# Performance work log

Hardware: AMD Instinct MI355X
Metric: run time of the kernel (lower is better)

Reference implementation:

```python
"""Hybrid bidirectional encoder trunk (Hymba-style parallel head groups).

Each layer:
  h   = RMSNorm_pre(x)
  p   = h @ w_in                      # single combined input projection, columns split among groups
  yc  = short gated conv mixer on p[..., :3*D_CONV]   (8 heads x 64 channels)
  yf  = Re(2-D DFT over (positions, 64 group channels)) on p[..., 3*D_CONV:]  (8 channel groups x 64)
  m   = concat(HeadRMSNorm(yc), HeadRMSNorm(yf)) @ w_out
  x   = x + RMSNorm_post(m)
  f   = relu(RMSNorm_pre2(x) @ w_up)^2 @ w_down
  x   = x + RMSNorm_post2(f)

Inputs:  x_prompt (BATCH, SEQ, D_MODEL), x_sample (DEC_BATCH, DEC_SEQ, D_MODEL), per-layer weights stacked on a leading DEPTH axis.
Outputs: (y_prompt (BATCH, SEQ, D_MODEL), y_sample (DEC_BATCH, DEC_SEQ, D_MODEL)).
"""
import jax, jax.numpy as jnp
from jax import lax

D_MODEL = 1024
BATCH = 2
SEQ = 16384
DEPTH = 4
DEC_BATCH = 8
DEC_SEQ = 8192

D_MIX = D_MODEL
HEAD_DIM = 64
D_CONV = D_MIX // 2
D_FOURIER = D_MIX - D_CONV
N_CONV_HEADS = D_CONV // HEAD_DIM
N_FOURIER_GROUPS = D_FOURIER // HEAD_DIM
CONV_WIDTH = 3
D_FF = 4 * D_MODEL
D_IN_PROJ = 3 * D_CONV + D_FOURIER
EPS = 1e-6


def rms_norm(x, g):
    xf = x.astype(jnp.float32)
    y = xf * lax.rsqrt(jnp.mean(xf * xf, axis=-1, keepdims=True) + EPS)
    return (y * g.astype(jnp.float32)).astype(x.dtype)


def head_rms_norm(u, g, n_heads):
    b, s, d = u.shape
    uf = u.astype(jnp.float32).reshape(b, s, n_heads, d // n_heads)
    uf = uf * lax.rsqrt(jnp.mean(uf * uf, axis=-1, keepdims=True) + EPS)
    return (uf.reshape(b, s, d) * g.astype(jnp.float32)).astype(u.dtype)


def short_conv_mixer(u, conv_w):
    gate_b, gate_c, v = jnp.split(u, 3, axis=-1)
    z = gate_c * v
    zp = jnp.pad(z, ((0, 0), (1, 1), (0, 0)))
    conv = zp[:, :-2] * conv_w[0] + zp[:, 1:-1] * conv_w[1] + zp[:, 2:] * conv_w[2]
    return gate_b * conv


def fourier_mixer(u):
    b, s, d = u.shape
    ug = u.astype(jnp.float32).reshape(b, s, N_FOURIER_GROUPS, HEAD_DIM)
    yg = jnp.fft.fftn(ug, axes=(1, 3), norm="ortho").real
    return yg.reshape(b, s, d).astype(u.dtype)


def encoder_layer(x, g_mix_pre, w_in, conv_w, g_conv_out, g_fourier_out, w_out,
                  g_mix_post, g_mlp_pre, w_up, w_down, g_mlp_post):
    h = rms_norm(x, g_mix_pre)
    p = jnp.einsum("bsd,de->bse", h, w_in)
    yc = short_conv_mixer(p[..., :3 * D_CONV], conv_w)
    yf = fourier_mixer(p[..., 3 * D_CONV:])
    merged = jnp.concatenate(
        [head_rms_norm(yc, g_conv_out, N_CONV_HEADS),
         head_rms_norm(yf, g_fourier_out, N_FOURIER_GROUPS)], axis=-1)
    m = jnp.einsum("bse,ed->bsd", merged, w_out)
    x = x + rms_norm(m, g_mix_post)
    h2 = rms_norm(x, g_mlp_pre)
    a = jax.nn.relu(jnp.einsum("bsd,df->bsf", h2, w_up))
    f = jnp.einsum("bsf,fd->bsd", a * a, w_down)
    return x + rms_norm(f, g_mlp_post)


def run_trunk(x, g_mix_pre, w_in, conv_w, g_conv_out, g_fourier_out, w_out,
              g_mix_post, g_mlp_pre, w_up, w_down, g_mlp_post):
    for l in range(DEPTH):
        x = encoder_layer(x, g_mix_pre[l], w_in[l], conv_w[l], g_conv_out[l],
                          g_fourier_out[l], w_out[l], g_mix_post[l], g_mlp_pre[l],
                          w_up[l], w_down[l], g_mlp_post[l])
    return x


def setup_inputs(seed: int = 0) -> dict:
    key = jax.random.key(seed)
    ks = jax.random.split(key, 13)
    f32 = jnp.float32

    def gain(k, d):
        return 1.0 + 0.05 * jax.random.normal(k, (DEPTH, d), f32)

    return {
        "x_prompt": jax.random.normal(ks[0], (BATCH, SEQ, D_MODEL), f32),
        "x_sample": jax.random.normal(ks[1], (DEC_BATCH, DEC_SEQ, D_MODEL), f32),
        "g_mix_pre": gain(ks[2], D_MODEL),
        "w_in": jax.random.normal(ks[3], (DEPTH, D_MODEL, D_IN_PROJ), f32) * D_MODEL ** -0.5,
        "conv_w": jax.random.normal(ks[4], (DEPTH, CONV_WIDTH, D_CONV), f32) * CONV_WIDTH ** -0.5,
        "g_conv_out": gain(ks[5], D_CONV),
        "g_fourier_out": gain(ks[6], D_FOURIER),
        "w_out": jax.random.normal(ks[7], (DEPTH, D_MIX, D_MODEL), f32) * D_MIX ** -0.5,
        "g_mix_post": gain(ks[8], D_MODEL),
        "g_mlp_pre": gain(ks[9], D_MODEL),
        "w_up": jax.random.normal(ks[10], (DEPTH, D_MODEL, D_FF), f32) * D_MODEL ** -0.5,
        "w_down": jax.random.normal(ks[11], (DEPTH, D_FF, D_MODEL), f32) * D_FF ** -0.5,
        "g_mlp_post": gain(ks[12], D_MODEL),
    }


def reference(x_prompt, x_sample, g_mix_pre, w_in, conv_w, g_conv_out, g_fourier_out,
              w_out, g_mix_post, g_mlp_pre, w_up, w_down, g_mlp_post):
    y_prompt = run_trunk(x_prompt, g_mix_pre, w_in, conv_w, g_conv_out, g_fourier_out,
                         w_out, g_mix_post, g_mlp_pre, w_up, w_down, g_mlp_post)
    y_sample = run_trunk(x_sample, g_mix_pre, w_in, conv_w, g_conv_out, g_fourier_out,
                         w_out, g_mix_post, g_mlp_pre, w_up, w_down, g_mlp_post)
    return (y_prompt, y_sample)
```

## Files before the change

### kernel.hip

```cpp
#include <hip/hip_runtime.h>
#include <hip/hip_cooperative_groups.h>
#include <cstdio>
namespace cg = cooperative_groups;

#define LAS __attribute__((address_space(3)))
typedef unsigned short bf16_t;
typedef short bf16x8 __attribute__((ext_vector_type(8)));
typedef float f32x4 __attribute__((ext_vector_type(4)));
typedef float f32x2 __attribute__((ext_vector_type(2)));
typedef unsigned u32x4 __attribute__((ext_vector_type(4)));
typedef unsigned u32x2 __attribute__((ext_vector_type(2)));

constexpr int D = 1024, DIN = 2048, DFF = 4096, NL = 4;
constexpr int SP = 16384, BP = 2, SS = 8192, BS = 8;
constexpr int TP = BP * SP, TS = BS * SS, T = TP + TS;
constexpr float EPS = 1e-6f;
constexpr int NCH = 2;
constexpr int TCH = T / NCH;

constexpr size_t MiB = (size_t)1 << 20;
constexpr size_t WS_W = 1 * MiB;
constexpr size_t WL_IN = 0, WL_OUT = 4 * MiB, WL_UP = 6 * MiB, WL_DN = 14 * MiB, WL_SZ = 22 * MiB;
constexpr size_t WS_X = WS_W + NL * WL_SZ;
constexpr size_t WS_H = WS_X + (size_t)T * D * 2;
constexpr size_t WS_INTER = WS_H + (size_t)T * D * 2;
constexpr size_t WS_MF = WS_INTER + (size_t)T * 256 * 8;
constexpr size_t WS_RS = WS_MF + (size_t)T * D * 2;
constexpr size_t WS_END = WS_RS + 1 * MiB;

constexpr int LDS_STAGE = 131072, LDS_MISC = LDS_STAGE, LDS_BYTES = LDS_STAGE + 4096;
constexpr int NTHREADS = 512, NWAVES = 8;

struct Params {
    const float* xp; const float* xs; const float* g_mix_pre; const float* w_in; const float* conv_w;
    const float* g_conv_out; const float* g_fourier_out; const float* w_out; const float* g_mix_post;
    const float* g_mlp_pre; const float* w_up; const float* w_down; const float* g_mlp_post;
    float* out; unsigned char* ws;
};

__device__ __forceinline__ unsigned cvt_pk_bf16(float lo, float hi) { unsigned r; asm volatile("v_cvt_pk_bf16_f32 %0, %1, %2" : "=v"(r) : "v"(lo), "v"(hi)); return r; }
__device__ __forceinline__ float bf_lo(unsigned w) { return __uint_as_float(w << 16); }
__device__ __forceinline__ float bf_hi(unsigned w) { return __uint_as_float(w & 0xffff0000u); }
__device__ __forceinline__ float wave_sum(float v) {
#pragma unroll
    for (int o = 1; o < 64; o <<= 1) v += __shfl_xor(v, o);
    return v;
}
__device__ __forceinline__ void load8(const bf16_t* ptr, float (&v)[8]) {
    const u32x4 q = *(const u32x4*)ptr;
    v[0] = bf_lo(q.x); v[1] = bf_hi(q.x); v[2] = bf_lo(q.y); v[3] = bf_hi(q.y); v[4] = bf_lo(q.z); v[5] = bf_hi(q.z); v[6] = bf_lo(q.w); v[7] = bf_hi(q.w);
}

namespace pg8 {
constexpr int BM = 256, BK = 64, HALF = 128, HTB = HALF * BK * 2, STAGE_BYTES = 8 * HTB, NXCD = 8, WGM = 8;
__device__ __forceinline__ int lds_byte(int r, int c) { const int st = (r >> 4) * 2 + (c >> 5), rr = r & 15, cc = c & 31, ob = rr * 64 + cc * 2; return st * 1024 + (ob ^ (((ob >> 9) & 1) << 5)); }
__device__ __forceinline__ void stage_rc(int b, int& R, int& C) { const int st = b / 1024, sb = b % 1024, swz = sb ^ (((sb >> 9) & 1) << 5); R = (st >> 1) * 16 + swz / 64; C = (st & 1) * 32 + (swz % 64) / 2; }
__device__ __forceinline__ int perm32(int rho) { const int n = rho >> 4, i = rho & 15; return 8 * (i >> 2) + 4 * n + (i & 3); }

struct Unit { int pm, pn; };
struct Gemm { const bf16_t* A; const bf16_t* Bt; int M, N, K; };

struct StaticOrder {
    int nM, nN, nwg, G, c;
    __device__ void init(int M, int N, int G_, int c_) { nM = M / BM; nN = N / BM; nwg = nM * nN; G = G_; c = c_; }
    __device__ bool next(int i, Unit& u) const {
        const long L = (long)i * G + c; if (L >= nwg) return false;
        int wgid = (int)L; { const int q = nwg / NXCD, r = nwg % NXCD, xcd = wgid % NXCD, off = wgid / NXCD; wgid = (xcd < r ? xcd * (q + 1) : r * (q + 1) + (xcd - r) * q) + off; }
        const int nig = WGM * nN, gid = wgid / nig, fm = gid * WGM, gsz = (nM - fm) < WGM ? (nM - fm) : WGM;
        u.pm = fm + ((wgid % nig) % gsz); u.pn = (wgid % nig) / gsz; return true;
    }
};

struct EpiBf16 {
    bf16_t* O; int ldc; int act; const float* rs;
    __device__ __forceinline__ void operator()(const f32x4 (&acc)[2][2][4][2], const Unit& u, int wr, int wc, int fr, int fq) const {
        const int row0 = u.pm * BM + wr * 64 + fr; const int col0 = u.pn * BM + wc * 32 + 8 * fq;
#pragma unroll
        for (int ai = 0; ai < 2; ++ai)
#pragma unroll
            for (int m = 0; m < 4; ++m) { bf16_t* rowp = O + (size_t)(row0 + ai * HALF + m * 16) * ldc + col0; const float sc = rs ? rs[row0 + ai * HALF + m * 16] : 1.f;
#pragma unroll
                for (int bj = 0; bj < 2; ++bj) { f32x4 v0 = acc[ai][bj][m][0] * sc, v1 = acc[ai][bj][m][1] * sc;
                    if (act) {
#pragma unroll
                        for (int j = 0; j < 4; ++j) { const float a0 = fmaxf(v0[j], 0.f), a1 = fmaxf(v1[j], 0.f); v0[j] = a0 * a0; v1[j] = a1 * a1; } }
                    u32x4 w; w.x = cvt_pk_bf16(v0[0], v0[1]); w.y = cvt_pk_bf16(v0[2], v0[3]); w.z = cvt_pk_bf16(v1[0], v1[1]); w.w = cvt_pk_bf16(v1[2], v1[3]);
                    *(u32x4*)(rowp + bj * HALF) = w; } }
    }
};

template <class Epi, class Sched>
__device__ __forceinline__ void gemm_phase(LAS unsigned char* lds, const Gemm g, const Sched& S, const Epi& E) {
    int tid_ = threadIdx.x; asm volatile("" : "+v"(tid_));
    const int tid = tid_, wid = __builtin_amdgcn_readfirstlane(tid >> 6), lane = tid & 63, wr = wid >> 2, wc = wid & 3, fr = lane & 15, fq = lane >> 4;
    const int K = g.K, nt = K / BK;
    unsigned voffA[2], voffB[2];
#pragma unroll
    for (int i = 0; i < 2; ++i) { int R, C; stage_rc(tid * 16 + i * 8192, R, C); const int Rb = (R & ~31) + perm32(R & 31);
        voffA[i] = (unsigned)(R * K + C) * 2u; voffB[i] = (unsigned)(Rb * K + C) * 2u; }
    const size_t kstep = (size_t)(BK * 2);
    const size_t hstep = (size_t)HALF * K * 2;
    const size_t tstep = 2 * hstep;
    const unsigned ldsw = (unsigned)wid * 1024u;
    const int aoff = lds_byte(wr * 64 + fr, fq * 8), boff = lds_byte(wc * 32 + fr, fq * 8);
#define PG8_SA(b, h) (((b) * 2 + (h)) * HTB)
#define PG8_SB(b, h) ((4 + (b) * 2 + (h)) * HTB)
#define PG8_STAGE(bufoff, gbase, voff) do { _Pragma("unroll") for (int _i = 0; _i < 2; ++_i) \
        __builtin_amdgcn_global_load_lds((const unsigned*)((const char*)(gbase) + (voff)[_i]), (LAS unsigned*)(lds + (bufoff) + ldsw + _i * 8192), 16, 0, 0); } while (0)
#define PG8_LDA(dst, b, h) do { _Pragma("unroll") for (int m = 0; m < 4; ++m) _Pragma("unroll") for (int k = 0; k < 2; ++k) dst[m][k] = *(const LAS bf16x8*)(lds + PG8_SA(b, h) + aoff + m * 2048 + k * 1024); } while (0)
#define PG8_LDB(dst, b, h) do { _Pragma("unroll") for (int n = 0; n < 2; ++n) _Pragma("unroll") for (int k = 0; k < 2; ++k) dst[n][k] = *(const LAS bf16x8*)(lds + PG8_SB(b, h) + boff + n * 2048 + k * 1024); } while (0)
#define PG8_MMA(ai, bj, At, Bt) do { __builtin_amdgcn_s_setprio(1); _Pragma("unroll") for (int m = 0; m < 4; ++m) _Pragma("unroll") for (int n = 0; n < 2; ++n) _Pragma("unroll") for (int k = 0; k < 2; ++k) \
        acc[ai][bj][m][n] = __builtin_amdgcn_mfma_f32_16x16x32_bf16(Bt[n][k], At[m][k], acc[ai][bj][m][n], 0, 0, 0); __builtin_amdgcn_s_setprio(0); } while (0)
#define PG8_WAIT_V(n) asm volatile("s_waitcnt vmcnt(" #n ")" ::: "memory")
#define PG8_WAIT_L(n) asm volatile("s_waitcnt lgkmcnt(" #n ")" ::: "memory")
#define PG8_BAR __builtin_amdgcn_s_barrier()
#define PG8_SCHED __builtin_amdgcn_sched_barrier(0)
    Unit cur, nxt; int ui = 0;
    if (!S.next(0, cur)) return;
    f32x4 acc[2][2][4][2];
#pragma unroll
    for (int a = 0; a < 2; ++a)
#pragma unroll
        for (int b = 0; b < 2; ++b)
#pragma unroll
            for (int m = 0; m < 4; ++m)
#pragma unroll
                for (int n = 0; n < 2; ++n) acc[a][b][m][n] = (f32x4){0.f, 0.f, 0.f, 0.f};
    bf16x8 At[4][2], B0[2][2], B1[2][2];
    const char* cA = (const char*)g.A + (size_t)cur.pm * tstep; const char* cB = (const char*)g.Bt + (size_t)cur.pn * tstep;
    PG8_STAGE(PG8_SB(0, 0), cB, voffB); PG8_STAGE(PG8_SA(0, 0), cA, voffA); PG8_STAGE(PG8_SB(0, 1), cB + hstep, voffB); PG8_STAGE(PG8_SA(0, 1), cA + hstep, voffA);
    if (wr == 1) PG8_BAR;
    PG8_WAIT_V(4); PG8_BAR;
    PG8_STAGE(PG8_SB(1, 0), cB + kstep, voffB); PG8_STAGE(PG8_SA(1, 0), cA + kstep, voffA); PG8_STAGE(PG8_SB(1, 1), cB + hstep + kstep, voffB);
    PG8_WAIT_V(6); PG8_BAR;
    for (;;) {
        const bool has_next = S.next(ui + 1, nxt);
        const char* nA = has_next ? (const char*)g.A + (size_t)nxt.pm * tstep : cA; const char* nB = has_next ? (const char*)g.Bt + (size_t)nxt.pn * tstep : cB;
        for (int t = 0; t < nt; t += 2) {
            const bool last = (t == nt - 2);
            const char* a1 = cA + (size_t)(t + 1) * kstep;
            const char* a2 = last ? nA : cA + (size_t)(t + 2) * kstep; const char* b2 = last ? nB : cB + (size_t)(t + 2) * kstep;
            const char* a3 = a2 + kstep; const char* b3 = b2 + kstep;
            PG8_LDB(B0, 0, 0); PG8_SCHED; PG8_LDA(At, 0, 0); PG8_STAGE(PG8_SA(1, 1), a1 + hstep, voffA);
            PG8_WAIT_L(8); PG8_BAR; PG8_WAIT_L(0); PG8_MMA(0, 0, At, B0); PG8_BAR; PG8_SCHED;
            PG8_LDB(B1, 0, 1); PG8_STAGE(PG8_SB(0, 0), b2, voffB);
            PG8_BAR; PG8_WAIT_L(0); PG8_MMA(0, 1, At, B1); PG8_BAR;
            PG8_LDA(At, 0, 1); PG8_STAGE(PG8_SA(0, 0), a2, voffA);
            PG8_BAR; PG8_WAIT_L(0); PG8_MMA(1, 0, At, B0); PG8_BAR; PG8_SCHED;
            PG8_STAGE(PG8_SB(0, 1), b2 + hstep, voffB);
            PG8_WAIT_V(6); PG8_BAR; PG8_MMA(1, 1, At, B1); PG8_BAR;
            PG8_LDB(B0, 1, 0); PG8_SCHED; PG8_LDA(At, 1, 0); PG8_STAGE(PG8_SA(0, 1), a2 + hstep, voffA);
            PG8_WAIT_L(8); PG8_BAR; PG8_WAIT_L(0); PG8_MMA(0, 0, At, B0); PG8_BAR; PG8_SCHED;
            PG8_LDB(B1, 1, 1); PG8_STAGE(PG8_SB(1, 0), b3, voffB);
            PG8_BAR; PG8_WAIT_L(0); PG8_MMA(0, 1, At, B1); PG8_BAR;
            PG8_LDA(At, 1, 1); PG8_STAGE(PG8_SA(1, 0), a3, voffA);
            PG8_BAR; PG8_WAIT_L(0); PG8_MMA(1, 0, At, B0); PG8_BAR; PG8_SCHED;
            PG8_STAGE(PG8_SB(1, 1), b3 + hstep, voffB);
            PG8_WAIT_V(6); PG8_BAR; PG8_MMA(1, 1, At, B1); PG8_BAR;
        }
        E(acc, cur, wr, wc, fr, fq);
        if (!has_next) break;
#pragma unroll
        for (int a = 0; a < 2; ++a)
#pragma unroll
            for (int b = 0; b < 2; ++b)
#pragma unroll
                for (int m = 0; m < 4; ++m)
#pragma unroll
                    for (int n = 0; n < 2; ++n) acc[a][b][m][n] = (f32x4){0.f, 0.f, 0.f, 0.f};
        cur = nxt; cA = nA; cB = nB; ++ui;
    }
    PG8_WAIT_V(0);
    if (wr == 0) PG8_BAR;
    PG8_BAR;
#undef PG8_SA
#undef PG8_SB
#undef PG8_STAGE
#undef PG8_LDA
#undef PG8_LDB
#undef PG8_MMA
#undef PG8_WAIT_V
#undef PG8_WAIT_L
#undef PG8_BAR
#undef PG8_SCHED
}
}

__device__ __forceinline__ void p0_transpose_item(const float* W, int K, int ldN, int nblk, bf16_t* WT, const float* gain, LAS float* scr, int item, int lane) {
    const int kb = item / nblk, nb = item % nblk, k0 = 64 * kb, n0 = 32 * nb;
#pragma unroll 8
    for (int i = 0; i < 32; ++i) { const int kk = 2 * i + (lane >> 5); const float gk = gain ? gain[k0 + kk] : 1.f;
        scr[kk * 33 + (lane & 31)] = W[(size_t)(k0 + kk) * ldN + n0 + (lane & 31)] * gk; }
    asm volatile("s_waitcnt lgkmcnt(0)" ::: "memory");
    const int c = lane & 7;
#pragma unroll
    for (int j = 0; j < 4; ++j) { const int n = (lane >> 3) + 8 * j; const LAS float* s = scr + (8 * c) * 33 + n;
        u32x4 o; o.x = cvt_pk_bf16(s[0 * 33], s[1 * 33]); o.y = cvt_pk_bf16(s[2 * 33], s[3 * 33]); o.z = cvt_pk_bf16(s[4 * 33], s[5 * 33]); o.w = cvt_pk_bf16(s[6 * 33], s[7 * 33]);
        *(u32x4*)(WT + (size_t)(n0 + n) * K + k0 + 8 * c) = o; }
    asm volatile("s_waitcnt lgkmcnt(0)" ::: "memory");
}
__device__ __forceinline__ void p0_fold_item(const float* Win  , const float* gpre, bf16_t* WT  , const LAS float* tab, int item, int lane) {
    const int kb = item >> 3, g = item & 7, k = kb * 64 + lane;
    const float gk = gpre[k] * 0.125f;
    const f32x4* src = (const f32x4*)(Win + (size_t)k * DIN + 1536 + g * 64);
    float row[64];
#pragma unroll
    for (int i = 0; i < 16; ++i) { const f32x4 v = src[i]; row[4 * i] = v.x * gk; row[4 * i + 1] = v.y * gk; row[4 * i + 2] = v.z * gk; row[4 * i + 3] = v.w * gk; }
    for (int j = 0; j < 64; ++j) {
        const int cj = (j == 0) ? 0 : (j == 1 ? 32 : (j >> 1)), off = (j >= 2 && (j & 1)) ? 16 : 0;
        float acc = 0.f;
#pragma unroll
        for (int d = 0; d < 64; ++d) acc += row[d] * tab[(cj * d + off) & 63];
        WT[(size_t)(1536 + g * 64 + j) * D + k] = (bf16_t)(cvt_pk_bf16(acc, 0.f) & 0xffffu);
    }
}
__device__ __forceinline__ void x_row_init(const float* xrow, bf16_t* orow, float* rs, int lane) {
    const f32x4* xr = (const f32x4*)xrow + lane;
    f32x4 v[4]; float s = 0.f;
#pragma unroll
    for (int j = 0; j < 4; ++j) { v[j] = xr[64 * j]; s += (v[j].x * v[j].x + v[j].y * v[j].y) + (v[j].z * v[j].z + v[j].w * v[j].w); }
    const float rstd = rsqrtf(wave_sum(s) * (1.f / D) + EPS);
    u32x2* o8 = (u32x2*)orow + lane;
#pragma unroll
    for (int j = 0; j < 4; ++j) { u32x2 w; w.x = cvt_pk_bf16(v[j].x, v[j].y); w.y = cvt_pk_bf16(v[j].z, v[j].w); o8[64 * j] = w; }
    if (lane == 0) *rs = rstd;
}

template <int NR>
__device__ __forceinline__ void row_pass_rows(bf16_t* X, const bf16_t* MF, const float* gain, float* rs, float* outf, int t0, int lane) {
    u32x4 xa[NR][2], ma[NR][2];
#pragma unroll
    for (int r = 0; r < NR; ++r) { const u32x4* xr = (const u32x4*)(X + (size_t)(t0 + r) * D); const u32x4* mr = (const u32x4*)(MF + (size_t)(t0 + r) * D);
        xa[r][0] = xr[lane]; xa[r][1] = xr[64 + lane]; ma[r][0] = mr[lane]; ma[r][1] = mr[64 + lane]; }
    float g[16];
    { const f32x4* g0 = (const f32x4*)(gain + lane * 8); const f32x4* g1 = (const f32x4*)(gain + 512 + lane * 8);
#pragma unroll
      for (int h = 0; h < 2; ++h) { const f32x4 a = g0[h], b = g1[h];
#pragma unroll
        for (int k = 0; k < 4; ++k) { g[4 * h + k] = a[k]; g[8 + 4 * h + k] = b[k]; } } }
#pragma unroll
    for (int r = 0; r < NR; ++r) {
        float x[16], m[16];
#pragma unroll
        for (int h = 0; h < 2; ++h) { const u32x4 xq = xa[r][h], mq = ma[r][h];
            x[8 * h + 0] = bf_lo(xq.x); x[8 * h + 1] = bf_hi(xq.x); x[8 * h + 2] = bf_lo(xq.y); x[8 * h + 3] = bf_hi(xq.y); x[8 * h + 4] = bf_lo(xq.z); x[8 * h + 5] = bf_hi(xq.z); x[8 * h + 6] = bf_lo(xq.w); x[8 * h + 7] = bf_hi(xq.w);
            m[8 * h + 0] = bf_lo(mq.x); m[8 * h + 1] = bf_hi(mq.x); m[8 * h + 2] = bf_lo(mq.y); m[8 * h + 3] = bf_hi(mq.y); m[8 * h + 4] = bf_lo(mq.z); m[8 * h + 5] = bf_hi(mq.z); m[8 * h + 6] = bf_lo(mq.w); m[8 * h + 7] = bf_hi(mq.w); }
        float sm = 0.f;
#pragma unroll
        for (int k = 0; k < 16; ++k) sm += m[k] * m[k];
        const float rm = rsqrtf(wave_sum(sm) * (1.f / D) + EPS);
        float s1 = 0.f;
#pragma unroll
        for (int k = 0; k < 16; ++k) { x[k] = x[k] + m[k] * rm * g[k]; s1 += x[k] * x[k]; }
        if (outf) {
            f32x4* o = (f32x4*)(outf + (size_t)(t0 + r) * D);
            o[lane * 2] = (f32x4){x[0], x[1], x[2], x[3]}; o[lane * 2 + 1] = (f32x4){x[4], x[5], x[6], x[7]};
            o[128 + lane * 2] = (f32x4){x[8], x[9], x[10], x[11]}; o[128 + lane * 2 + 1] = (f32x4){x[12], x[13], x[14], x[15]};
        } else {
            const float r1 = rsqrtf(wave_sum(s1) * (1.f / D) + EPS);
            u32x4* xo = (u32x4*)(X + (size_t)(t0 + r) * D);
            u32x4 w0, w1;
            w0.x = cvt_pk_bf16(x[0], x[1]); w0.y = cvt_pk_bf16(x[2], x[3]); w0.z = cvt_pk_bf16(x[4], x[5]); w0.w = cvt_pk_bf16(x[6], x[7]);
            w1.x = cvt_pk_bf16(x[8], x[9]); w1.y = cvt_pk_bf16(x[10], x[11]); w1.z = cvt_pk_bf16(x[12], x[13]); w1.w = cvt_pk_bf16(x[14], x[15]);
            xo[lane] = w0; xo[64 + lane] = w1;
            if (lane == 0) rs[t0 + r] = r1;
        }
    }
}

__device__ __forceinline__ void conv_wave_item(const bf16_t* p, const float* cw, bf16_t* Hm, int t0, int pos0, int S, int lane) {
    float w0[8], w1[8], w2[8];
    { const f32x4* a = (const f32x4*)(cw + lane * 8); const f32x4* b = (const f32x4*)(cw + 512 + lane * 8); const f32x4* c = (const f32x4*)(cw + 1024 + lane * 8);
#pragma unroll
      for (int h = 0; h < 2; ++h) { const f32x4 va = a[h], vb = b[h], vc = c[h];
#pragma unroll
        for (int k = 0; k < 4; ++k) { w0[4 * h + k] = va[k]; w1[4 * h + k] = vb[k]; w2[4 * h + k] = vc[k]; } } }
    float zp[8], zc[8], zn[8], ga[8], gb[8];
    const bf16_t* base = p + (size_t)t0 * DIN + lane * 8;
    if (pos0 == 0) {
#pragma unroll
        for (int k = 0; k < 8; ++k) zp[k] = 0.f;
    } else { load8(base - DIN + 512, ga); load8(base - DIN + 1024, gb);
#pragma unroll
        for (int k = 0; k < 8; ++k) zp[k] = ga[k] * gb[k]; }
    load8(base + 512, ga); load8(base + 1024, gb);
#pragma unroll
    for (int k = 0; k < 8; ++k) zc[k] = ga[k] * gb[k];
#pragma unroll 4
    for (int i = 0; i < 16; ++i) {
        const bf16_t* r = base + (size_t)i * DIN;
        if (pos0 + i + 1 == S) {
#pragma unroll
            for (int k = 0; k < 8; ++k) zn[k] = 0.f;
        } else { load8(r + DIN + 512, ga); load8(r + DIN + 1024, gb);
#pragma unroll
            for (int k = 0; k < 8; ++k) zn[k] = ga[k] * gb[k]; }
        load8(r, gb);
        float y[8], ss = 0.f;
#pragma unroll
        for (int k = 0; k < 8; ++k) { y[k] = gb[k] * (zp[k] * w0[k] + zc[k] * w1[k] + zn[k] * w2[k]); ss += y[k] * y[k]; }
        ss += __shfl_xor(ss, 1); ss += __shfl_xor(ss, 2); ss += __shfl_xor(ss, 4);
        const float rs = rsqrtf(ss * (1.f / 64.f) + EPS);
        u32x4 o; o.x = cvt_pk_bf16(y[0] * rs, y[1] * rs); o.y = cvt_pk_bf16(y[2] * rs, y[3] * rs); o.z = cvt_pk_bf16(y[4] * rs, y[5] * rs); o.w = cvt_pk_bf16(y[6] * rs, y[7] * rs);
        *(u32x4*)(Hm + (size_t)(t0 + i) * D + lane * 8) = o;
#pragma unroll
        for (int k = 0; k < 8; ++k) { zp[k] = zc[k]; zc[k] = zn[k]; }
    }
}

__device__ __forceinline__ LAS f32x2* fft_stages(LAS f32x2* X, LAS f32x2* Y, const LAS f32x2* tw, int ntile, int log2n, int tid) {
    const int n = 1 << log2n, half = n >> 1, twsh = 7 - log2n;
    const int total = ntile * half * 32;
    for (int st = 0; st < log2n; ++st) {
        const int s = 1 << st;
        for (int idx = tid; idx < total; idx += NTHREADS) {
            const int c = idx & 31, jj = idx >> 5, tile = jj >> (log2n - 1), j = jj & (half - 1);
            const int p = j >> st, base = tile * n * 32;
            const f32x2 a = X[base + j * 32 + c], b = X[base + (j + half) * 32 + c];
            const f32x2 w = tw[(p << st) << twsh];
            const f32x2 sm = a + b, df = a - b;
            const int o = base + (j + s * p) * 32 + c;
            Y[o] = sm;
            Y[o + s * 32] = (f32x2){df.x * w.x - df.y * w.y, df.x * w.y + df.y * w.x};
        }
        __syncthreads();
        LAS f32x2* t = X; X = Y; Y = t;
    }
    return X;
}
__device__ __forceinline__ int seq_base(int bs) { return bs < BP ? bs * SP : TP + (bs - BP) * SS; }

__device__ __forceinline__ void fft_pass1_item(const bf16_t* p, f32x2* inter, LAS unsigned char* lds, const LAS f32x2* tw, int item, int tid) {
    int bs, g, n2, S, log2N2;
    if (item < 2048) { bs = item >> 10; const int r = item & 1023; n2 = r >> 3; g = r & 7; S = SP; log2N2 = 7; }
    else { const int it = item - 2048; bs = BP + (it >> 9); const int r = it & 511; n2 = r >> 3; g = r & 7; S = SS; log2N2 = 6; }
    const int N2 = 1 << log2N2, tb = seq_base(bs);
    LAS f32x2* X = (LAS f32x2*)lds; LAS f32x2* Y = (LAS f32x2*)(lds + 65536);
#pragma unroll
    for (int i = 0; i < 2; ++i) { const int q = tid + NTHREADS * i, row = q >> 3, ch = q & 7;
        const u32x4 v = *(const u32x4*)(p + (size_t)(tb + N2 * row + n2) * DIN + 1536 + g * 64 + ch * 8);
        LAS f32x4* dst = (LAS f32x4*)(X + row * 32 + ch * 4);
        dst[0] = (f32x4){bf_lo(v.x), bf_hi(v.x), bf_lo(v.y), bf_hi(v.y)}; dst[1] = (f32x4){bf_lo(v.z), bf_hi(v.z), bf_lo(v.w), bf_hi(v.w)}; }
    __syncthreads();
    const LAS f32x2* R = fft_stages(X, Y, tw, 1, 7, tid);
    f32x2* ob = inter + (size_t)tb * 256 + (size_t)g * S * 32;
    const float invS = 1.f / (float)S;
#pragma unroll
    for (int i = 0; i < 8; ++i) { const int idx = tid + NTHREADS * i, c = idx & 31, k1 = idx >> 5;
        const f32x2 v = R[k1 * 32 + c];
        float sn, cs; sincospif(-2.0f * (float)(n2 * k1) * invS, &sn, &cs);
        ob[(size_t)(k1 * N2 + n2) * 32 + c] = (f32x2){v.x * cs - v.y * sn, v.x * sn + v.y * cs}; }
    __syncthreads();
}

__device__ __forceinline__ void fft_pass2_item(const f32x2* inter, bf16_t* Hm, LAS unsigned char* lds, const LAS f32x2* tw, int item, int tid) {
    int bs, g, ip, S, log2N2;
    if (item < 1024) { bs = item >> 9; const int r = item & 511; g = r >> 6; ip = r & 63; S = SP; log2N2 = 7; }
    else { const int it = item - 1024; bs = BP + (it >> 9); const int r = it & 511; g = r >> 6; ip = r & 63; S = SS; log2N2 = 6; }
    const int N2 = 1 << log2N2, tb = seq_base(bs);
    const int k1a = ip == 0 ? 0 : ip, k1b = ip == 0 ? 64 : 128 - ip;
    LAS f32x2* X = (LAS f32x2*)lds; LAS f32x2* Y = (LAS f32x2*)(lds + 65536);
    const f32x2* ib = inter + (size_t)tb * 256 + (size_t)g * S * 32;
    const int chunks = N2 * 16;
    for (int idx = tid; idx < 2 * chunks; idx += NTHREADS) { const int h = idx >= chunks, r = idx - h * chunks;
        const f32x4 v = ((const f32x4*)(ib + (size_t)((h ? k1b : k1a) * N2) * 32))[r];
        ((LAS f32x4*)(X + h * N2 * 32))[r] = v; }
    __syncthreads();
    const LAS f32x2* R = fft_stages(X, Y, tw, 2, log2N2, tid);
    LAS bf16_t* Ost = (LAS bf16_t*)((R == X) ? Y : X);
    const float sc = rsqrtf((float)S);
    for (int idx = tid; idx < 2 * N2 * 32; idx += NTHREADS) {
        const int c = idx & 31, tl = idx >> 5, h = tl >> log2N2, k2 = tl & (N2 - 1);
        const int ph = (ip == 0) ? h : 1 - h;
        const int k2p = (ip == 0 && h == 0) ? ((N2 - k2) & (N2 - 1)) : (N2 - 1 - k2);
        const f32x2 own = R[(h * N2 + k2) * 32 + c], par = R[(ph * N2 + k2p) * 32 + c];
        float v1 = (c == 0) ? 0.5f * (own.x + par.x) : own.x, v2 = (c == 0) ? 0.5f * (own.y + par.y) : par.x;
        v1 *= sc; v2 *= sc;
        float ss = v1 * v1 + v2 * v2;
        ss += __shfl_xor(ss, 1); ss += __shfl_xor(ss, 2); ss += __shfl_xor(ss, 4); ss += __shfl_xor(ss, 8); ss += __shfl_xor(ss, 16);
        const float rs = rsqrtf(ss * (1.f / 64.f) + EPS);
        Ost[tl * 64 + c] = (bf16_t)(cvt_pk_bf16(v1 * rs, 0.f) & 0xffffu);
        Ost[tl * 64 + (c == 0 ? 32 : 64 - c)] = (bf16_t)(cvt_pk_bf16(v2 * rs, 0.f) & 0xffffu);
    }
    __syncthreads();
    for (int idx = tid; idx < 2 * N2 * 8; idx += NTHREADS) {
        const int tl = idx >> 3, ch = idx & 7, h = tl >> log2N2, k2 = tl & (N2 - 1);
        const int tok = tb + (h ? k1b : k1a) + 128 * k2;
        *(u32x4*)(Hm + (size_t)tok * D + 512 + g * 64 + ch * 8) = ((const LAS u32x4*)Ost)[idx];
    }
    __syncthreads();
}


#define XB_TMO      128
#define XB_XCNT(j)  (256  + 64 * (j))
#define XB_XSUB(j)  (1280 + 64 * (j))
#define XB_XGEN(j)  (2304 + 64 * (j))
#define XB_TOP      3328
#define XB_TOPGEN   3392
#define XCD_BAR_WORDS 3456
#define XB_SPIN_CAP (1u << 20)
__device__ __forceinline__ unsigned xb_ld(unsigned* p)              { return __hip_atomic_load(p, __ATOMIC_RELAXED, __HIP_MEMORY_SCOPE_AGENT); }
__device__ __forceinline__ unsigned xb_add(unsigned* p, unsigned v) { return __hip_atomic_fetch_add(p, v, __ATOMIC_RELAXED, __HIP_MEMORY_SCOPE_AGENT); }
__device__ __forceinline__ unsigned xb_xcc_id() { return (unsigned)__builtin_amdgcn_s_getreg((3 << 11) | 20) & 0xFu; }
#define XB_SPIN(cond, bar) do { unsigned _sp = 0; while (cond) { __builtin_amdgcn_s_sleep(1); \
    if ((++_sp & 255u) == 0u) { if (xb_ld(&(bar)[XB_TMO])) break; if (_sp > XB_SPIN_CAP) { atomicAdd(&(bar)[XB_TMO], 1u); break; } } } } while (0)
struct XcdBarrier { unsigned* bar; unsigned x; volatile LAS unsigned* st; };
__device__ __forceinline__ XcdBarrier xcd_barrier_post(unsigned* bar, volatile LAS unsigned* st) {
    XcdBarrier b; b.bar = bar; b.x = xb_xcc_id(); b.st = st;
    if (threadIdx.x == 0) (void)xb_add(&bar[XB_XCNT(b.x)], 1u);
    return b;
}
__device__ __forceinline__ void xcd_barrier_complete(unsigned* bar, unsigned x, unsigned& nloc, unsigned& nx) {
    const unsigned G = gridDim.x * gridDim.y * gridDim.z;
    unsigned sum, cnt, mine, sp = 0u;
    for (;;) {
        sum = 0u; cnt = 0u; mine = 0u;
#pragma unroll
        for (unsigned j = 0; j < 16; ++j) { const unsigned c = xb_ld(&bar[XB_XCNT(j)]); sum += c; cnt += (c > 0u) ? 1u : 0u; mine = (j == x) ? c : mine; }
        if (sum == G) break;
        __builtin_amdgcn_s_sleep(1);
        if ((++sp & 255u) == 0u) { if (xb_ld(&bar[XB_TMO])) break; if (sp > XB_SPIN_CAP) { atomicAdd(&bar[XB_TMO], 1u); break; } }
    }
    nloc = mine > 0u ? mine : 1u; nx = cnt > 0u ? cnt : 1u;
}
__device__ __forceinline__ void xcd_barrier(const XcdBarrier& b) {
    asm volatile("s_waitcnt vmcnt(0)" ::: "memory");
    __syncthreads();
    if (threadIdx.x == 0) {
        unsigned* bar = b.bar;
        __builtin_amdgcn_s_waitcnt(0);
        unsigned nloc = b.st[0], nx = b.st[1];
        if (nloc == 0u) { xcd_barrier_complete(bar, b.x, nloc, nx); b.st[0] = nloc; b.st[1] = nx; }
        const unsigned old = xb_add(&bar[XB_XSUB(b.x)], 1u);
        const unsigned gen = old / nloc;
        if (old + 1u == (gen + 1u) * nloc) {
            __builtin_amdgcn_fence(__ATOMIC_RELEASE, "agent");
            asm volatile("s_waitcnt vmcnt(0)" ::: "memory");
            const unsigned og = xb_add(&bar[XB_TOP], 1u);
            const unsigned tg = og / nx;
            if (og + 1u == (tg + 1u) * nx) xb_add(&bar[XB_TOPGEN], 1u);
            else XB_SPIN(xb_ld(&bar[XB_TOPGEN]) == tg, bar);
            __builtin_amdgcn_fence(__ATOMIC_ACQUIRE, "agent");
            xb_add(&bar[XB_XGEN(b.x)], 1u);
            asm volatile("s_waitcnt vmcnt(0)" ::: "memory");
        } else {
            XB_SPIN(xb_ld(&bar[XB_XGEN(b.x)]) == gen, bar);
            __builtin_amdgcn_fence(__ATOMIC_ACQUIRE, "agent");
            asm volatile("s_waitcnt vmcnt(0)" ::: "memory");
        }
    }
    __syncthreads();
}

__global__ void __launch_bounds__(NTHREADS, 2) fwd_megakernel(Params P) {
    extern __shared__ __attribute__((aligned(16))) unsigned char shm[];
    cg::grid_group grid = cg::this_grid();
    LAS unsigned char* lds = (LAS unsigned char*)shm;
    const int G = gridDim.x, bid = blockIdx.x, NGW = G * NWAVES;
#define FRESH() int tid = threadIdx.x; asm volatile("" : "+v"(tid)); const int lane = tid & 63, wave = __builtin_amdgcn_readfirstlane(tid >> 6), gw = bid * NWAVES + wave; (void)lane; (void)gw
#define TAB ((LAS float*)(lds + LDS_MISC))
#define TWD ((LAS f32x2*)(lds + LDS_MISC + 512))
    { FRESH();
      if (tid < 64) { TAB[tid] = cospif((float)tid * (1.f / 32.f)); float sn, cs; sincospif((float)tid * (1.f / 64.f), &sn, &cs); TWD[tid] = (f32x2){cs, -sn}; }
      if (tid < 4) ((volatile LAS unsigned*)(lds + LDS_MISC + 1024))[tid] = 0u; }
    __syncthreads();
    const XcdBarrier xbar = xcd_barrier_post((unsigned*)P.ws, (volatile LAS unsigned*)(lds + LDS_MISC + 1024));
#define GSYNC() xcd_barrier(xbar)

    unsigned char* ws = P.ws;
#define Xb ((bf16_t*)(ws + WS_X))
#define Hb ((bf16_t*)(ws + WS_H))
#define Pb ((bf16_t*)P.out)
#define Ib ((f32x2*)(ws + WS_INTER))
#define MFb ((bf16_t*)(ws + WS_MF))
#define Ab ((bf16_t*)P.out)
#define RSb ((float*)(ws + WS_RS))

    {
        FRESH();
        LAS float* scr = (LAS float*)(lds + wave * 8704);
        constexpr int I_IN = 16 * 48, I_OUT = 16 * 32, I_UP = 16 * 128, I_DN = 64 * 32, I_F = 128, I_L = I_IN + I_OUT + I_UP + I_DN + I_F;
        for (int it = gw; it < NL * I_L; it += NGW) {
            const int l = it / I_L; int r = it % I_L;
            bf16_t* Wl = (bf16_t*)(ws + WS_W + (size_t)l * WL_SZ);
            const float* win = P.w_in + (size_t)l * D * DIN;
            if (r < I_IN) { p0_transpose_item(win, D, DIN, 48, Wl + WL_IN / 2, P.g_mix_pre + l * D, scr, r, lane); continue; } r -= I_IN;
            if (r < I_OUT) {
                const int kb = r / 32; const float* gsrc = kb < 8 ? P.g_conv_out + l * 512 : P.g_fourier_out + l * 512 - 512;
                p0_transpose_item(P.w_out + (size_t)l * D * D, D, D, 32, Wl + WL_OUT / 2, gsrc, scr, r, lane); continue; } r -= I_OUT;
            if (r < I_UP) { p0_transpose_item(P.w_up + (size_t)l * D * DFF, D, DFF, 128, Wl + WL_UP / 2, P.g_mlp_pre + l * D, scr, r, lane); continue; } r -= I_UP;
            if (r < I_DN) { p0_transpose_item(P.w_down + (size_t)l * DFF * D, DFF, D, 32, Wl + WL_DN / 2, nullptr, scr, r, lane); continue; } r -= I_DN;
            p0_fold_item(win, P.g_mix_pre + l * D, Wl + WL_IN / 2, TAB, r, lane);
        }
        for (int t = gw; t < T; t += NGW) x_row_init(t < TP ? P.xp + (size_t)t * D : P.xs + (size_t)(t - TP) * D, Xb + (size_t)t * D, RSb + t, lane);
    }
    grid.sync();

    for (int l = 0; l < NL; ++l) {
        const bf16_t* Wl = (const bf16_t*)(ws + WS_W + (size_t)l * WL_SZ);
        { pg8::Gemm g{Xb, Wl + WL_IN / 2, T, DIN, D}; pg8::StaticOrder S; S.init(T, DIN, G, bid); pg8::EpiBf16 E{Pb, DIN, 0, RSb};
          pg8::gemm_phase(lds, g, S, E); }
        GSYNC();
        {
            FRESH();
            constexpr int NCONV = T / 128, NP1 = 2048 + 4096;
            for (int it = bid; it < NCONV + NP1; it += G) {
                if (it < NCONV) { const int t0 = it * 128 + wave * 16; const int S = t0 < TP ? SP : SS; const int pos0 = t0 < TP ? (t0 & (SP - 1)) : ((t0 - TP) & (SS - 1));
                    conv_wave_item(Pb, P.conv_w + (size_t)l * 3 * 512, Hb, t0, pos0, S, lane); }
                else fft_pass1_item(Pb, Ib, lds, TWD, it - NCONV, tid);
            }
        }
        GSYNC();
        { FRESH();
          for (int it = bid; it < 1024 + 4096; it += G) fft_pass2_item(Ib, Hb, lds, TWD, it, tid); }
        GSYNC();
        { pg8::Gemm g{Hb, Wl + WL_OUT / 2, T, D, D}; pg8::StaticOrder S; S.init(T, D, G, bid); pg8::EpiBf16 E{MFb, D, 0, nullptr};
          pg8::gemm_phase(lds, g, S, E); }
        GSYNC();
        { FRESH();
          for (int t = gw * 4; t < T; t += NGW * 4) row_pass_rows<4>(Xb, MFb, P.g_mix_post + l * D, RSb, nullptr, t, lane); }
        GSYNC();
        for (int ch = 0; ch < NCH; ++ch) {
            { pg8::Gemm g{Xb + (size_t)ch * TCH * D, Wl + WL_UP / 2, TCH, DFF, D}; pg8::StaticOrder S; S.init(TCH, DFF, G, bid); pg8::EpiBf16 E{Ab, DFF, 1, RSb + ch * TCH};
              pg8::gemm_phase(lds, g, S, E); }
            GSYNC();
            { pg8::Gemm g{Ab, Wl + WL_DN / 2, TCH, D, DFF}; pg8::StaticOrder S; S.init(TCH, D, G, bid); pg8::EpiBf16 E{MFb + (size_t)ch * TCH * D, D, 0, nullptr};
              pg8::gemm_phase(lds, g, S, E); }
            GSYNC();
        }
        { FRESH();
          float* outf = (l + 1 < NL) ? nullptr : P.out;
          for (int t = gw * 4; t < T; t += NGW * 4) row_pass_rows<4>(Xb, MFb, P.g_mlp_post + l * D, RSb, outf, t, lane); }
        if (l + 1 < NL) GSYNC();
    }
}

extern "C" void kernel_launch(void* const* d_in, const int* in_sizes, int n_in, void* d_out, int out_size, void* d_ws, size_t ws_size, hipStream_t stream) {
    static int grid_blocks = 0;
    if (grid_blocks == 0) {
        if (n_in != 13 || out_size != T * D || ws_size < WS_END) { fprintf(stderr, "kernel_launch: unexpected shapes (n_in %d, out %d, ws %zu, need %zu)\n", n_in, out_size, ws_size, (size_t)WS_END); grid_blocks = -1; return; }
        int dev = 0, cus = 0, per_cu = 0;
        hipGetDevice(&dev);
        hipDeviceGetAttribute(&cus, hipDeviceAttributeMultiprocessorCount, dev);
        if (hipFuncSetAttribute((const void*)fwd_megakernel, hipFuncAttributeMaxDynamicSharedMemorySize, LDS_BYTES) != hipSuccess) { fprintf(stderr, "kernel_launch: hipFuncSetAttribute failed\n"); grid_blocks = -1; return; }
        hipOccupancyMaxActiveBlocksPerMultiprocessor(&per_cu, (const void*)fwd_megakernel, NTHREADS, LDS_BYTES);
        if (per_cu < 1) { fprintf(stderr, "kernel_launch: occupancy query says %d blocks per CU\n", per_cu); per_cu = 1; }
        grid_blocks = cus * per_cu;
    }
    if (grid_blocks < 0) return;
    Params p{};
    p.xp = (const float*)d_in[0]; p.xs = (const float*)d_in[1]; p.g_mix_pre = (const float*)d_in[2]; p.w_in = (const float*)d_in[3]; p.conv_w = (const float*)d_in[4];
    p.g_conv_out = (const float*)d_in[5]; p.g_fourier_out = (const float*)d_in[6]; p.w_out = (const float*)d_in[7]; p.g_mix_post = (const float*)d_in[8];
    p.g_mlp_pre = (const float*)d_in[9]; p.w_up = (const float*)d_in[10]; p.w_down = (const float*)d_in[11]; p.g_mlp_post = (const float*)d_in[12];
    p.out = (float*)d_out; p.ws = (unsigned char*)d_ws;
    if (hipMemsetAsync(d_ws, 0, 16384, stream) != hipSuccess) { fprintf(stderr, "kernel_launch: memset failed\n"); return; }
    void* args[] = {&p};
    hipError_t e = hipLaunchCooperativeKernel((const void*)fwd_megakernel, dim3(grid_blocks), dim3(NTHREADS), args, LDS_BYTES, stream);
    if (e != hipSuccess) fprintf(stderr, "cooperative launch failed: %s (grid %d)\n", hipGetErrorString(e), grid_blocks);
}
```

Measured before the change: 11.92 ms.

## Replace LDS radix-2 FFT passes with bf16 MFMA DFT matmuls and bf16 intermediate

Both FFT passes now run as dense DFT matrix products on MFMA units, with bf16 twiddle fragments computed once per block into registers, instead of log2(n) radix-2 butterfly stages that each end in a __syncthreads over LDS. The inter-pass buffer becomes bf16 rather than f32 complex, halving its traffic. Next-item global loads are software-pipelined into registers, the transposed LDS tile uses an XOR swizzle, and pass 2 is split into templated variants per sequence length. The trade-off is bf16 rounding of both inputs and DFT coefficients, which loses accuracy compared with the f32 butterflies, and more DFT arithmetic per element.

```diff
diff --git a/kernel.hip b/kernel.hip
--- a/kernel.hip
+++ b/kernel.hip
@@ -28,7 +28,7 @@
 constexpr size_t WS_RS = WS_MF + (size_t)T * D * 2;
 constexpr size_t WS_END = WS_RS + 1 * MiB;
 
-constexpr int LDS_STAGE = 131072, LDS_MISC = LDS_STAGE, LDS_BYTES = LDS_STAGE + 4096;
+constexpr int LDS_STAGE = 131072, LDS_MISC = 139264, LDS_BYTES = LDS_MISC + 4096;
 constexpr int NTHREADS = 512, NWAVES = 8;
 
 struct Params {
@@ -308,89 +308,139 @@
     }
 }
 
-__device__ __forceinline__ LAS f32x2* fft_stages(LAS f32x2* X, LAS f32x2* Y, const LAS f32x2* tw, int ntile, int log2n, int tid) {
-    const int n = 1 << log2n, half = n >> 1, twsh = 7 - log2n;
-    const int total = ntile * half * 32;
-    for (int st = 0; st < log2n; ++st) {
-        const int s = 1 << st;
-        for (int idx = tid; idx < total; idx += NTHREADS) {
-            const int c = idx & 31, jj = idx >> 5, tile = jj >> (log2n - 1), j = jj & (half - 1);
-            const int p = j >> st, base = tile * n * 32;
-            const f32x2 a = X[base + j * 32 + c], b = X[base + (j + half) * 32 + c];
-            const f32x2 w = tw[(p << st) << twsh];
-            const f32x2 sm = a + b, df = a - b;
-            const int o = base + (j + s * p) * 32 + c;
-            Y[o] = sm;
-            Y[o + s * 32] = (f32x2){df.x * w.x - df.y * w.y, df.x * w.y + df.y * w.x};
-        }
-        __syncthreads();
-        LAS f32x2* t = X; X = Y; Y = t;
-    }
-    return X;
-}
+constexpr int XSTR = 272;
+constexpr int RSTR = 34;
+constexpr int LDS_XT = 0, LDS_R = 36864, LDS_OST = 106496;
+#define LBAR() do { asm volatile("s_waitcnt lgkmcnt(0)" ::: "memory"); __builtin_amdgcn_s_barrier(); asm volatile("" ::: "memory"); } while (0)
 __device__ __forceinline__ int seq_base(int bs) { return bs < BP ? bs * SP : TP + (bs - BP) * SS; }
 
-__device__ __forceinline__ void fft_pass1_item(const bf16_t* p, f32x2* inter, LAS unsigned char* lds, const LAS f32x2* tw, int item, int tid) {
-    int bs, g, n2, S, log2N2;
+__device__ __forceinline__ void dft_frags(bf16x8 (&Br)[4], bf16x8 (&Bi)[4], int log2n, int kt, int lane) {
+    const int N = 1 << log2n, k = 16 * kt + (lane & 15); const float sc = 2.f / (float)N;
+#pragma unroll
+    for (int ks = 0; ks < 4; ++ks) { u32x4 wr, wi;
+#pragma unroll
+        for (int e2 = 0; e2 < 4; ++e2) { float c0, s0, c1, s1; const int n0 = 32 * ks + 8 * (lane >> 4) + 2 * e2;
+            sincospif(-(float)((n0 * k) & (N - 1)) * sc, &s0, &c0); sincospif(-(float)(((n0 + 1) * k) & (N - 1)) * sc, &s1, &c1);
+            wr[e2] = cvt_pk_bf16(c0, c1); wi[e2] = cvt_pk_bf16(s0, s1); }
+        Br[ks] = __builtin_bit_cast(bf16x8, wr); Bi[ks] = __builtin_bit_cast(bf16x8, wi); }
+}
+__device__ __forceinline__ void xt_write(LAS unsigned char* xt, int rp, int ch, const u32x4 va, const u32x4 vb) {
+    LAS unsigned char* base = xt + (8 * ch) * XSTR + ((((rp >> 2) ^ ch) << 4) + (rp & 3) * 4);
+#pragma unroll
+    for (int e2 = 0; e2 < 4; ++e2) {
+        *(LAS unsigned*)(base + (2 * e2) * XSTR) = (va[e2] & 0xffffu) | (vb[e2] << 16);
+        *(LAS unsigned*)(base + (2 * e2 + 1) * XSTR) = (va[e2] >> 16) | (vb[e2] & 0xffff0000u); }
+}
+__device__ __forceinline__ void dft_mfma(const LAS unsigned char* xt, int log2n, const bf16x8 (&Br)[4], const bf16x8 (&Bi)[4], f32x4 (&Pa)[4], f32x4 (&Qa)[4], int lane) {
+#pragma unroll
+    for (int it = 0; it < 4; ++it) { Pa[it] = (f32x4){0.f, 0.f, 0.f, 0.f}; Qa[it] = (f32x4){0.f, 0.f, 0.f, 0.f}; }
+#pragma unroll
+    for (int ks = 0; ks < 4; ++ks) if (ks < (1 << (log2n - 5))) {
+#pragma unroll
+        for (int it = 0; it < 4; ++it) { const int col = 16 * it + (lane & 15), gr = 4 * ks + (lane >> 4);
+            const bf16x8 a = *(const LAS bf16x8*)(xt + col * XSTR + ((gr ^ (col >> 3)) << 4));
+            Pa[it] = __builtin_amdgcn_mfma_f32_16x16x32_bf16(a, Br[ks], Pa[it], 0, 0, 0);
+            Qa[it] = __builtin_amdgcn_mfma_f32_16x16x32_bf16(a, Bi[ks], Qa[it], 0, 0, 0); } }
+}
+
+__device__ __forceinline__ void p1_decode(int item, int& bs, int& g, int& n2, int& S, int& log2N2) {
     if (item < 2048) { bs = item >> 10; const int r = item & 1023; n2 = r >> 3; g = r & 7; S = SP; log2N2 = 7; }
     else { const int it = item - 2048; bs = BP + (it >> 9); const int r = it & 511; n2 = r >> 3; g = r & 7; S = SS; log2N2 = 6; }
-    const int N2 = 1 << log2N2, tb = seq_base(bs);
-    LAS f32x2* X = (LAS f32x2*)lds; LAS f32x2* Y = (LAS f32x2*)(lds + 65536);
-#pragma unroll
-    for (int i = 0; i < 2; ++i) { const int q = tid + NTHREADS * i, row = q >> 3, ch = q & 7;
-        const u32x4 v = *(const u32x4*)(p + (size_t)(tb + N2 * row + n2) * DIN + 1536 + g * 64 + ch * 8);
-        LAS f32x4* dst = (LAS f32x4*)(X + row * 32 + ch * 4);
-        dst[0] = (f32x4){bf_lo(v.x), bf_hi(v.x), bf_lo(v.y), bf_hi(v.y)}; dst[1] = (f32x4){bf_lo(v.z), bf_hi(v.z), bf_lo(v.w), bf_hi(v.w)}; }
-    __syncthreads();
-    const LAS f32x2* R = fft_stages(X, Y, tw, 1, 7, tid);
-    f32x2* ob = inter + (size_t)tb * 256 + (size_t)g * S * 32;
-    const float invS = 1.f / (float)S;
-#pragma unroll
-    for (int i = 0; i < 8; ++i) { const int idx = tid + NTHREADS * i, c = idx & 31, k1 = idx >> 5;
-        const f32x2 v = R[k1 * 32 + c];
-        float sn, cs; sincospif(-2.0f * (float)(n2 * k1) * invS, &sn, &cs);
-        ob[(size_t)(k1 * N2 + n2) * 32 + c] = (f32x2){v.x * cs - v.y * sn, v.x * sn + v.y * cs}; }
-    __syncthreads();
-}
-
-__device__ __forceinline__ void fft_pass2_item(const f32x2* inter, bf16_t* Hm, LAS unsigned char* lds, const LAS f32x2* tw, int item, int tid) {
-    int bs, g, ip, S, log2N2;
-    if (item < 1024) { bs = item >> 9; const int r = item & 511; g = r >> 6; ip = r & 63; S = SP; log2N2 = 7; }
-    else { const int it = item - 1024; bs = BP + (it >> 9); const int r = it & 511; g = r >> 6; ip = r & 63; S = SS; log2N2 = 6; }
-    const int N2 = 1 << log2N2, tb = seq_base(bs);
-    const int k1a = ip == 0 ? 0 : ip, k1b = ip == 0 ? 64 : 128 - ip;
-    LAS f32x2* X = (LAS f32x2*)lds; LAS f32x2* Y = (LAS f32x2*)(lds + 65536);
-    const f32x2* ib = inter + (size_t)tb * 256 + (size_t)g * S * 32;
-    const int chunks = N2 * 16;
-    for (int idx = tid; idx < 2 * chunks; idx += NTHREADS) { const int h = idx >= chunks, r = idx - h * chunks;
-        const f32x4 v = ((const f32x4*)(ib + (size_t)((h ? k1b : k1a) * N2) * 32))[r];
-        ((LAS f32x4*)(X + h * N2 * 32))[r] = v; }
-    __syncthreads();
-    const LAS f32x2* R = fft_stages(X, Y, tw, 2, log2N2, tid);
-    LAS bf16_t* Ost = (LAS bf16_t*)((R == X) ? Y : X);
+}
+__device__ __forceinline__ void p1_load(const bf16_t* p, int item, int rp, int ch, u32x4& va, u32x4& vb) {
+    int bs, g, n2, S, l2; p1_decode(item, bs, g, n2, S, l2);
+    const bf16_t* src = p + (size_t)(seq_base(bs) + ((2 * rp) << l2) + n2) * DIN + 1536 + g * 64 + ch * 8;
+    va = *(const u32x4*)src; vb = *(const u32x4*)(src + ((size_t)DIN << l2));
+}
+__device__ __forceinline__ void fft_pass1(const bf16_t* p, bf16_t* inter, LAS unsigned char* lds, int bid, int G, int tid) {
+    constexpr int NP1 = 2048 + 4096;
+    const int lane = tid & 63, wave = __builtin_amdgcn_readfirstlane(tid >> 6), rp = tid >> 3, ch = tid & 7;
+    bf16x8 Br[4], Bi[4]; dft_frags(Br, Bi, 7, wave, lane);
+    u32x4 va, vb;
+    if (bid < NP1) p1_load(p, bid, rp, ch, va, vb);
+    int par = 0;
+    for (int item = bid; item < NP1; item += G, par ^= 1) {
+        LAS unsigned char* xt = lds + LDS_XT + par * (64 * XSTR);
+        xt_write(xt, rp, ch, va, vb);
+        if (item + G < NP1) p1_load(p, item + G, rp, ch, va, vb);
+        LBAR();
+        f32x4 Pa[4], Qa[4]; dft_mfma(xt, 7, Br, Bi, Pa, Qa, lane);
+        int bs, g, n2, S, l2; p1_decode(item, bs, g, n2, S, l2);
+        const int k1 = 16 * wave + (lane & 15), quad = lane >> 4;
+        float sn, cs; sincospif(-2.0f * (float)(n2 * k1) / (float)S, &sn, &cs);
+        bf16_t* dst = inter + ((size_t)seq_base(bs) * 8 + (size_t)g * S + ((size_t)k1 << l2) + n2) * 64 + 4 * quad;
+#pragma unroll
+        for (int it = 0; it < 4; ++it) {
+            const float r0 = Pa[it][0] - Qa[it][1], i0 = Pa[it][1] + Qa[it][0], r1 = Pa[it][2] - Qa[it][3], i1 = Pa[it][3] + Qa[it][2];
+            u32x2 w; w.x = cvt_pk_bf16(r0 * cs - i0 * sn, r0 * sn + i0 * cs); w.y = cvt_pk_bf16(r1 * cs - i1 * sn, r1 * sn + i1 * cs);
+            *(u32x2*)(dst + 16 * it) = w; }
+    }
+    LBAR();
+}
+
+__device__ __forceinline__ void p2_decode(int item, int& bs, int& g, int& k1a, int& k1b, int& ip) {
+    int r;
+    if (item < 1024) { bs = item >> 9; r = item & 511; } else { const int it = item - 1024; bs = BP + (it >> 9); r = it & 511; }
+    g = r >> 6; ip = r & 63; k1a = ip; k1b = ip == 0 ? 64 : 128 - ip;
+}
+template <int LOG2N>
+__device__ __forceinline__ void fft_pass2(const bf16_t* inter, bf16_t* Hm, LAS unsigned char* lds, int item0, int item_end, int G, int tid) {
+    constexpr int N2 = 1 << LOG2N, NTASK = N2 / 64, S = (LOG2N == 7) ? SP : SS;
+    const int lane = tid & 63, wave = __builtin_amdgcn_readfirstlane(tid >> 6);
+    bf16x8 Br[4], Bi[4]; dft_frags(Br, Bi, LOG2N, LOG2N == 7 ? wave : (wave & 3), lane);
+    u32x4 va[NTASK], vb[NTASK];
+#define P2_LOAD(item_) do { int bs_, g_, ka_, kb_, ip_; p2_decode(item_, bs_, g_, ka_, kb_, ip_); \
+        const bf16_t* ib_ = inter + ((size_t)seq_base(bs_) * 8 + (size_t)g_ * S) * 64; \
+        _Pragma("unroll") for (int j = 0; j < NTASK; ++j) { const int q = tid + NTHREADS * j, h = q / (4 * N2), r = q % (4 * N2), rp = r >> 3, ch = r & 7; \
+            const bf16_t* src = ib_ + ((size_t)((h ? kb_ : ka_) * N2 + 2 * rp)) * 64 + ch * 8; va[j] = *(const u32x4*)src; vb[j] = *(const u32x4*)(src + 64); } } while (0)
+    if (item0 < item_end) P2_LOAD(item0);
+    LAS f32x2* R = (LAS f32x2*)(lds + LDS_R);
+    LAS bf16_t* Ost = (LAS bf16_t*)(lds + LDS_OST);
     const float sc = rsqrtf((float)S);
-    for (int idx = tid; idx < 2 * N2 * 32; idx += NTHREADS) {
-        const int c = idx & 31, tl = idx >> 5, h = tl >> log2N2, k2 = tl & (N2 - 1);
-        const int ph = (ip == 0) ? h : 1 - h;
-        const int k2p = (ip == 0 && h == 0) ? ((N2 - k2) & (N2 - 1)) : (N2 - 1 - k2);
-        const f32x2 own = R[(h * N2 + k2) * 32 + c], par = R[(ph * N2 + k2p) * 32 + c];
-        float v1 = (c == 0) ? 0.5f * (own.x + par.x) : own.x, v2 = (c == 0) ? 0.5f * (own.y + par.y) : par.x;
-        v1 *= sc; v2 *= sc;
-        float ss = v1 * v1 + v2 * v2;
-        ss += __shfl_xor(ss, 1); ss += __shfl_xor(ss, 2); ss += __shfl_xor(ss, 4); ss += __shfl_xor(ss, 8); ss += __shfl_xor(ss, 16);
-        const float rs = rsqrtf(ss * (1.f / 64.f) + EPS);
-        Ost[tl * 64 + c] = (bf16_t)(cvt_pk_bf16(v1 * rs, 0.f) & 0xffffu);
-        Ost[tl * 64 + (c == 0 ? 32 : 64 - c)] = (bf16_t)(cvt_pk_bf16(v2 * rs, 0.f) & 0xffffu);
-    }
-    __syncthreads();
-    for (int idx = tid; idx < 2 * N2 * 8; idx += NTHREADS) {
-        const int tl = idx >> 3, ch = idx & 7, h = tl >> log2N2, k2 = tl & (N2 - 1);
-        const int tok = tb + (h ? k1b : k1a) + 128 * k2;
-        *(u32x4*)(Hm + (size_t)tok * D + 512 + g * 64 + ch * 8) = ((const LAS u32x4*)Ost)[idx];
-    }
-    __syncthreads();
-}
-
+    for (int item = item0; item < item_end; item += G) {
+#pragma unroll
+        for (int j = 0; j < NTASK; ++j) { const int q = tid + NTHREADS * j, h = q / (4 * N2), r = q % (4 * N2);
+            xt_write(lds + LDS_XT + h * (64 * XSTR), r >> 3, r & 7, va[j], vb[j]); }
+        if (item + G < item_end) P2_LOAD(item + G);
+        LBAR();
+        {
+            f32x4 Pa[4], Qa[4]; const int quad = lane >> 4;
+#pragma unroll
+            for (int hh = 0; hh < (LOG2N == 7 ? 2 : 1); ++hh) {
+                const int h = (LOG2N == 7) ? hh : (wave >> 2), kt = (LOG2N == 7) ? wave : (wave & 3);
+                dft_mfma(lds + LDS_XT + h * (64 * XSTR), LOG2N, Br, Bi, Pa, Qa, lane);
+                LAS f32x2* Rr = R + (h * N2 + 16 * kt + (lane & 15)) * RSTR + 2 * quad;
+#pragma unroll
+                for (int it = 0; it < 4; ++it)
+                    *(LAS f32x4*)(Rr + 8 * it) = (f32x4){Pa[it][0] - Qa[it][1], Pa[it][1] + Qa[it][0], Pa[it][2] - Qa[it][3], Pa[it][3] + Qa[it][2]};
+            }
+        }
+        LBAR();
+        int bs, g, k1a, k1b, ip; p2_decode(item, bs, g, k1a, k1b, ip);
+        const int tb = seq_base(bs);
+        for (int idx = tid; idx < 2 * N2 * 32; idx += NTHREADS) {
+            const int c = idx & 31, tl = idx >> 5, h = tl >> LOG2N, k2 = tl & (N2 - 1);
+            const int ph = (ip == 0) ? h : 1 - h;
+            const int k2p = (ip == 0 && h == 0) ? ((N2 - k2) & (N2 - 1)) : (N2 - 1 - k2);
+            const f32x2 own = R[(h * N2 + k2) * RSTR + c], par = R[(ph * N2 + k2p) * RSTR + c];
+            float v1 = (c == 0) ? 0.5f * (own.x + par.x) : own.x, v2 = (c == 0) ? 0.5f * (own.y + par.y) : par.x;
+            v1 *= sc; v2 *= sc;
+            float ss = v1 * v1 + v2 * v2;
+            ss += __shfl_xor(ss, 1); ss += __shfl_xor(ss, 2); ss += __shfl_xor(ss, 4); ss += __shfl_xor(ss, 8); ss += __shfl_xor(ss, 16);
+            const float rs = rsqrtf(ss * (1.f / 64.f) + EPS);
+            Ost[tl * 64 + c] = (bf16_t)(cvt_pk_bf16(v1 * rs, 0.f) & 0xffffu);
+            Ost[tl * 64 + (c == 0 ? 32 : 64 - c)] = (bf16_t)(cvt_pk_bf16(v2 * rs, 0.f) & 0xffffu);
+        }
+        LBAR();
+        for (int idx = tid; idx < 2 * N2 * 8; idx += NTHREADS) {
+            const int tl = idx >> 3, ch = idx & 7, h = tl >> LOG2N, k2 = tl & (N2 - 1);
+            const int tok = tb + (h ? k1b : k1a) + 128 * k2;
+            *(u32x4*)(Hm + (size_t)tok * D + 512 + g * 64 + ch * 8) = ((const LAS u32x4*)Ost)[idx];
+        }
+    }
+    LBAR();
+#undef P2_LOAD
+}
 
 #define XB_TMO      128
 #define XB_XCNT(j)  (256  + 64 * (j))
@@ -460,9 +510,8 @@
     const int G = gridDim.x, bid = blockIdx.x, NGW = G * NWAVES;
 #define FRESH() int tid = threadIdx.x; asm volatile("" : "+v"(tid)); const int lane = tid & 63, wave = __builtin_amdgcn_readfirstlane(tid >> 6), gw = bid * NWAVES + wave; (void)lane; (void)gw
 #define TAB ((LAS float*)(lds + LDS_MISC))
-#define TWD ((LAS f32x2*)(lds + LDS_MISC + 512))
     { FRESH();
-      if (tid < 64) { TAB[tid] = cospif((float)tid * (1.f / 32.f)); float sn, cs; sincospif((float)tid * (1.f / 64.f), &sn, &cs); TWD[tid] = (f32x2){cs, -sn}; }
+      if (tid < 64) TAB[tid] = cospif((float)tid * (1.f / 32.f));
       if (tid < 4) ((volatile LAS unsigned*)(lds + LDS_MISC + 1024))[tid] = 0u; }
     __syncthreads();
     const XcdBarrier xbar = xcd_barrier_post((unsigned*)P.ws, (volatile LAS unsigned*)(lds + LDS_MISC + 1024));
@@ -472,7 +521,7 @@
 #define Xb ((bf16_t*)(ws + WS_X))
 #define Hb ((bf16_t*)(ws + WS_H))
 #define Pb ((bf16_t*)P.out)
-#define Ib ((f32x2*)(ws + WS_INTER))
+#define Ib ((bf16_t*)(ws + WS_INTER))
 #define MFb ((bf16_t*)(ws + WS_MF))
 #define Ab ((bf16_t*)P.out)
 #define RSb ((float*)(ws + WS_RS))
@@ -504,16 +553,14 @@
         GSYNC();
         {
             FRESH();
-            constexpr int NCONV = T / 128, NP1 = 2048 + 4096;
-            for (int it = bid; it < NCONV + NP1; it += G) {
-                if (it < NCONV) { const int t0 = it * 128 + wave * 16; const int S = t0 < TP ? SP : SS; const int pos0 = t0 < TP ? (t0 & (SP - 1)) : ((t0 - TP) & (SS - 1));
-                    conv_wave_item(Pb, P.conv_w + (size_t)l * 3 * 512, Hb, t0, pos0, S, lane); }
-                else fft_pass1_item(Pb, Ib, lds, TWD, it - NCONV, tid);
-            }
+            constexpr int NCONV = T / 128;
+            for (int it = bid; it < NCONV; it += G) { const int t0 = it * 128 + wave * 16; const int S = t0 < TP ? SP : SS; const int pos0 = t0 < TP ? (t0 & (SP - 1)) : ((t0 - TP) & (SS - 1));
+                conv_wave_item(Pb, P.conv_w + (size_t)l * 3 * 512, Hb, t0, pos0, S, lane); }
+            fft_pass1(Pb, Ib, lds, bid, G, tid);
         }
         GSYNC();
-        { FRESH();
-          for (int it = bid; it < 1024 + 4096; it += G) fft_pass2_item(Ib, Hb, lds, TWD, it, tid); }
+        { FRESH(); fft_pass2<7>(Ib, Hb, lds, bid, 1024, G, tid); }
+        { FRESH(); fft_pass2<6>(Ib, Hb, lds, 1024 + bid, 1024 + 4096, G, tid); }
         GSYNC();
         { pg8::Gemm g{Hb, Wl + WL_OUT / 2, T, D, D}; pg8::StaticOrder S; S.init(T, D, G, bid); pg8::EpiBf16 E{MFb, D, 0, nullptr};
           pg8::gemm_phase(lds, g, S, E); }
```

Result: faster. 11.16 ms (-6.4%).
